# Performance work log

Hardware: AMD Instinct MI355X
Metric: run time of the kernel (lower is better)

The kernel has to match this reference:

```python
import math
import jax, jax.numpy as jnp
from jax import lax

D_MODEL = 1024
BATCH = 16
SEQ = 256
DEPTH = 4
DEC_BATCH = 8
DEC_SEQ = 1024
PAST_LEN = 512

GRID_W = 64
D_BRANCH = D_MODEL // 2
S5_GROUP = 16
S5_GROUPS = D_BRANCH // S5_GROUP
S5_STATE = 64
N_DIR = 2
DH = 64
N_HEADS = D_BRANCH // (2 * DH)
DV = 2 * DH
POOL_WINDOWS = (2, 4, 8, 16)
POOL_GROUP = D_BRANCH // len(POOL_WINDOWS)
D_FF = ((8 * D_MODEL // 3 + 255) // 256) * 256
N_MOD = 9
N_BRANCH = 3
IN_W = 5 * D_BRANCH + N_BRANCH * D_MODEL
SPLITS = [D_BRANCH, 2 * D_BRANCH, 3 * D_BRANCH, 4 * D_BRANCH, 5 * D_BRANCH]
ROPE_BASE = 10000.0
EPS = 1e-6
Q_BLOCK = 128
DENSE_MAX_KEYS = 2048


def rmsnorm(x, g):
    xf = x.astype(jnp.float32)
    y = xf * lax.rsqrt(jnp.mean(xf * xf, axis=-1, keepdims=True) + EPS)
    return (y * g.astype(jnp.float32)).astype(x.dtype)


def swiglu(h, w_in, w_out):
    a, b = jnp.split(h @ w_in, 2, axis=-1)
    return (jax.nn.silu(a) * b) @ w_out


def adaln(cvec, w_mod, b_mod):
    m = jax.nn.silu(cvec) @ w_mod + b_mod
    return m.reshape(cvec.shape[0], 1, N_MOD, D_MODEL)


def axial_rope_tables(L):
    rows = L // GRID_W
    row = jnp.repeat(jnp.arange(rows, dtype=jnp.float32), GRID_W)
    col = jnp.tile(jnp.arange(GRID_W, dtype=jnp.float32), rows)
    n_freq = DH // 4
    inv = ROPE_BASE ** (-jnp.arange(n_freq, dtype=jnp.float32) / n_freq)
    ar = row[:, None] * inv
    ac = col[:, None] * inv
    return jnp.cos(ar), jnp.sin(ar), jnp.cos(ac), jnp.sin(ac)


def apply_rope(x, tabs):
    cr, sr, cc, sc = [t[None, :, None, None, :].astype(x.dtype) for t in tabs]

    def rot(y, cs, sn):
        y1, y2 = jnp.split(y, 2, axis=-1)
        return jnp.concatenate([y1 * cs - y2 * sn, y2 * cs + y1 * sn], axis=-1)

    xr, xc = jnp.split(x, 2, axis=-1)
    return jnp.concatenate([rot(xr, cr, sr), rot(xc, cc, sc)], axis=-1)


def cmul(ar, ai, br, bi):
    return ar * br - ai * bi, ar * bi + ai * br


def scan_combine(e1, e2):
    a1r, a1i, b1r, b1i = e1
    a2r, a2i, b2r, b2i = e2
    ar, ai = cmul(a2r, a2i, a1r, a1i)
    br, bi = cmul(a2r, a2i, b1r, b1i)
    return ar, ai, br + b2r, bi + b2i


def s5_mixer(u, lam_re, lam_im, log_dt, b_re, b_im, c_re, c_im, d_skip, w_glu, h0):
    f32 = jnp.float32
    bsz, L, _ = u.shape
    uf = u.astype(f32).reshape(bsz, L, S5_GROUPS, S5_GROUP)
    y = uf * d_skip.astype(f32).reshape(S5_GROUPS, S5_GROUP)
    finals = []
    for d in range(N_DIR):
        lr = lam_re[d].astype(f32)
        li = lam_im[d].astype(f32)
        dt = jnp.exp(log_dt[d].astype(f32))[:, None]
        mag = jnp.exp(lr * dt)
        abr = mag * jnp.cos(li * dt)
        abi = mag * jnp.sin(li * dt)
        den = lr * lr + li * li
        nr = abr - 1.0
        kr = (nr * lr + abi * li) / den
        ki = (abi * lr - nr * li) / den
        br = b_re[d].astype(f32)
        bi = b_im[d].astype(f32)
        bbr = kr[..., None] * br - ki[..., None] * bi
        bbi = kr[..., None] * bi + ki[..., None] * br
        xr = jnp.einsum('blgc,gpc->blgp', uf, bbr)
        xi = jnp.einsum('blgc,gpc->blgp', uf, bbi)
        ar = jnp.broadcast_to(abr, xr.shape)
        ai = jnp.broadcast_to(abi, xi.shape)
        cum_r, cum_i, hr, hi = lax.associative_scan(scan_combine, (ar, ai, xr, xi), axis=1, reverse=(d == 1))
        if h0 is None:
            end = L - 1 if d == 0 else 0
            finals.append(jnp.stack([hr[:, end], hi[:, end]], axis=1))
        else:
            h0r = h0[:, d, 0].astype(f32)[:, None]
            h0i = h0[:, d, 1].astype(f32)[:, None]
            hr = hr + cum_r * h0r - cum_i * h0i
            hi = hi + cum_r * h0i + cum_i * h0r
        y = y + jnp.einsum('gcp,blgp->blgc', c_re[d].astype(f32), hr) - jnp.einsum('gcp,blgp->blgc', c_im[d].astype(f32), hi)
    y = jax.nn.gelu(y.reshape(bsz, L, D_BRANCH)).astype(u.dtype)
    y = y * jax.nn.sigmoid(y @ w_glu)
    final = jnp.stack(finals, axis=1).astype(u.dtype) if h0 is None else None
    return y, final


def diff_attention(q, keys, vals, lam, lam_init, g):
    bsz, Lq = q.shape[0], q.shape[1]
    scale = DH ** -0.5

    def attend(qb):
        s = jnp.einsum('bqhmd,bkhmd->bhmqk', qb, keys).astype(jnp.float32) * scale
        p = jax.nn.softmax(s, axis=-1)
        a = (p[:, :, 0] - lam * p[:, :, 1]).astype(vals.dtype)
        return jnp.einsum('bhqk,bkhe->bqhe', a, vals)

    if keys.shape[1] >= DENSE_MAX_KEYS:
        nb = Lq // Q_BLOCK
        qb = jnp.moveaxis(q.reshape(bsz, nb, Q_BLOCK, N_HEADS, 2, DH), 1, 0)
        o = lax.map(attend, qb)
        o = jnp.moveaxis(o, 0, 1).reshape(bsz, Lq, N_HEADS, DV)
    else:
        o = attend(q)
    o = rmsnorm(o, g) * (1.0 - lam_init)
    return o.reshape(bsz, Lq, N_HEADS * DV)


def pool_mixer(z, w_pool, scale):
    bsz, L, _ = z.shape
    zf = z.astype(jnp.float32).reshape(bsz, L, len(POOL_WINDOWS), POOL_GROUP)
    cs = jnp.concatenate([jnp.zeros_like(zf[:, :1]), jnp.cumsum(zf, axis=1)], axis=1)
    t = jnp.arange(L)
    outs = []
    for gi, w in enumerate(POOL_WINDOWS):
        lo = jnp.clip(t - w // 2, 0, L)
        hi = jnp.clip(t - w // 2 + w, 0, L)
        csg = cs[:, :, gi]
        mean = (csg[:, hi] - csg[:, lo]) / (hi - lo).astype(jnp.float32)[None, :, None]
        outs.append(mean - zf[:, :, gi])
    pooled = jnp.stack(outs, axis=2).astype(z.dtype)
    y = jnp.einsum('blgc,gcd->blgd', pooled, w_pool).reshape(bsz, L, D_BRANCH)
    return y * scale


def token_mixer(h, lp, layer_idx, ctx):
    bsz, L, _ = h.shape
    u, q, k, v, z, g = jnp.split(h @ lp['w_in'], SPLITS, axis=-1)
    q = q.reshape(bsz, L, N_HEADS, 2, DH)
    k = k.reshape(bsz, L, N_HEADS, 2, DH)
    v = v.reshape(bsz, L, N_HEADS, DV)
    f32 = jnp.float32
    lam_init = 0.8 - 0.6 * math.exp(-0.3 * layer_idx)
    lam = (jnp.exp(jnp.sum(lp['lam_q1'].astype(f32) * lp['lam_k1'].astype(f32)))
           - jnp.exp(jnp.sum(lp['lam_q2'].astype(f32) * lp['lam_k2'].astype(f32))) + lam_init)
    s5_args = (lp['lam_re'], lp['lam_im'], lp['log_dt'], lp['b_re'], lp['b_im'], lp['c_re'], lp['c_im'], lp['d_skip'], lp['w_glu'])
    if ctx is None:
        ya, s_fin = s5_mixer(u, *s5_args, None)
        yb = diff_attention(q, k, v, lam, lam_init, lp['attn_norm_g'])
        new = (k, v, s_fin)
    else:
        k_ctx, v_ctx, s_ctx = ctx
        tabs = axial_rope_tables(L)
        q = apply_rope(q, tabs)
        k = apply_rope(k, tabs)
        ya, _ = s5_mixer(u, *s5_args, s_ctx)
        yb = diff_attention(q, jnp.concatenate([k, k_ctx], axis=1), jnp.concatenate([v, v_ctx], axis=1),
                            lam, lam_init, lp['attn_norm_g'])
        new = None
    yc = pool_mixer(z, lp['w_pool'], lp['pool_scale'])
    ys = jnp.stack([ya, yb, yc], axis=2)
    gates = jax.nn.sigmoid(g.reshape(bsz, L, N_BRANCH, D_MODEL))
    merged = jnp.sum(gates * jnp.einsum('blnc,ncd->blnd', ys, lp['w_branch']), axis=2)
    return merged @ lp['w_out'], new


def trunk_layer(x, mod, lp, layer_idx, ctx):
    ng = lp['norm_g']
    n = rmsnorm(x, ng[0]) * (1.0 + mod[..., 1, :]) + mod[..., 0, :]
    x = x + 0.5 * mod[..., 2, :] * swiglu(n, lp['w_ffn_in'][0], lp['w_ffn_out'][0])
    n = rmsnorm(x, ng[1]) * (1.0 + mod[..., 4, :]) + mod[..., 3, :]
    y, new = token_mixer(n, lp, layer_idx, ctx)
    x = x + mod[..., 5, :] * y
    n = rmsnorm(x, ng[2]) * (1.0 + mod[..., 7, :]) + mod[..., 6, :]
    x = x + 0.5 * mod[..., 8, :] * swiglu(n, lp['w_ffn_in'][1], lp['w_ffn_out'][1])
    return x, new


def setup_inputs(seed: int = 0) -> dict:
    key = jax.random.key(seed)
    keys = list(jax.random.split(key, 40))
    f32 = jnp.float32

    def nrm(shape, s):
        return jax.random.normal(keys.pop(), shape, f32) * s

    G, P = S5_GROUPS, S5_STATE
    return {
        'x_prompt': nrm((BATCH, SEQ, D_MODEL), 1.0),
        'x_sample': nrm((DEC_BATCH, DEC_SEQ, D_MODEL), 1.0),
        'cache_k': nrm((DEC_BATCH, DEPTH, PAST_LEN, N_HEADS, 2, DH), 1.0),
        'cache_v': nrm((DEC_BATCH, DEPTH, PAST_LEN, N_HEADS, DV), 1.0),
        'state_ssm': nrm((DEC_BATCH, DEPTH, N_DIR, 2, G, P), 0.3),
        'c': nrm((DEC_BATCH, D_MODEL), 1.0),
        'c_ctx': nrm((D_MODEL,), 1.0),
        'norm_g': 1.0 + nrm((DEPTH, 3, D_MODEL), 0.02),
        'w_mod': nrm((DEPTH, D_MODEL, N_MOD * D_MODEL), 0.3 * D_MODEL ** -0.5),
        'b_mod': nrm((DEPTH, N_MOD * D_MODEL), 0.02),
        'w_ffn_in': nrm((DEPTH, 2, D_MODEL, 2 * D_FF), D_MODEL ** -0.5),
        'w_ffn_out': nrm((DEPTH, 2, D_FF, D_MODEL), D_FF ** -0.5),
        'w_in': nrm((DEPTH, D_MODEL, IN_W), D_MODEL ** -0.5),
        'ssm_lam_re': -0.5 + nrm((DEPTH, N_DIR, G, P), 0.01),
        'ssm_lam_im': jnp.pi * jnp.arange(P, dtype=f32) + nrm((DEPTH, N_DIR, G, P), 0.01),
        'ssm_log_dt': jax.random.uniform(keys.pop(), (DEPTH, N_DIR, G), f32, math.log(1e-3), math.log(1e-1)),
        'ssm_b_re': nrm((DEPTH, N_DIR, G, P, S5_GROUP), (2 * S5_GROUP) ** -0.5),
        'ssm_b_im': nrm((DEPTH, N_DIR, G, P, S5_GROUP), (2 * S5_GROUP) ** -0.5),
        'ssm_c_re': nrm((DEPTH, N_DIR, G, S5_GROUP, P), 0.5),
        'ssm_c_im': nrm((DEPTH, N_DIR, G, S5_GROUP, P), 0.5),
        'ssm_d': nrm((DEPTH, D_BRANCH), 0.5),
        'w_glu': nrm((DEPTH, D_BRANCH, D_BRANCH), D_BRANCH ** -0.5),
        'lam_q1': nrm((DEPTH, DH), 0.1),
        'lam_k1': nrm((DEPTH, DH), 0.1),
        'lam_q2': nrm((DEPTH, DH), 0.1),
        'lam_k2': nrm((DEPTH, DH), 0.1),
        'attn_norm_g': 1.0 + nrm((DEPTH, DV), 0.02),
        'w_pool': nrm((DEPTH, len(POOL_WINDOWS), POOL_GROUP, POOL_GROUP), POOL_GROUP ** -0.5),
        'pool_scale': 1.0 + nrm((DEPTH, D_BRANCH), 0.02),
        'w_branch': nrm((DEPTH, N_BRANCH, D_BRANCH, D_MODEL), D_BRANCH ** -0.5),
        'w_out': nrm((DEPTH, D_MODEL, D_MODEL), D_MODEL ** -0.5),
        'final_norm_g': 1.0 + nrm((D_MODEL,), 0.02),
    }


def reference(x_prompt, x_sample, cache_k, cache_v, state_ssm, c, c_ctx, norm_g, w_mod, b_mod, w_ffn_in, w_ffn_out,
              w_in, ssm_lam_re, ssm_lam_im, ssm_log_dt, ssm_b_re, ssm_b_im, ssm_c_re, ssm_c_im, ssm_d, w_glu,
              lam_q1, lam_k1, lam_q2, lam_k2, attn_norm_g, w_pool, pool_scale, w_branch, w_out, final_norm_g):
    xp = x_prompt
    xs = x_sample
    new_k, new_v, new_s = [], [], []
    for l in range(DEPTH):
        lp = dict(norm_g=norm_g[l], w_ffn_in=w_ffn_in[l], w_ffn_out=w_ffn_out[l], w_in=w_in[l],
                  lam_re=ssm_lam_re[l], lam_im=ssm_lam_im[l], log_dt=ssm_log_dt[l],
# ... rest of the reference not shown
```

## Files before the change

### kernel.hip

```cpp
#include <hip/hip_runtime.h>
#include <hip/hip_cooperative_groups.h>
#include <cstdio>
namespace cg = cooperative_groups;

#ifndef COOP
#define COOP 1
#endif

#define LAS __attribute__((address_space(3)))
#define GAS __attribute__((address_space(1)))
typedef unsigned short bf16_t;
typedef short bf16x8 __attribute__((ext_vector_type(8)));
typedef short s16x4 __attribute__((ext_vector_type(4)));
typedef float f32x2 __attribute__((ext_vector_type(2)));
typedef float f32x4 __attribute__((ext_vector_type(4)));
typedef float f32x16 __attribute__((ext_vector_type(16)));
typedef unsigned u32x4 __attribute__((ext_vector_type(4)));
typedef unsigned u32x2 __attribute__((ext_vector_type(2)));
typedef __bf16 nbf16x2 __attribute__((ext_vector_type(2)));
#define DI __device__ __forceinline__

constexpr int T_CTX = 4096, T_ALL = 12288, DM = 1024, DFF = 2816, INW = 5632, NPH = 50;
constexpr size_t OFF_X = 0;
constexpr size_t OFF_N = OFF_X + 50331648;
// ... 12 lines not shown
constexpr size_t OFF_AT = OFF_CM + 1048576;
constexpr size_t OFF_ROPE = OFF_AT + 131072;
constexpr size_t OFF_LAM = OFF_ROPE + 262144;
constexpr size_t OFF_W = OFF_LAM + 256;
constexpr size_t W_FI = 0;
constexpr size_t W_FO = W_FI + 11534336;
constexpr size_t W_IN = W_FO + 5767168;
constexpr size_t W_GLU = W_IN + 5767168;
constexpr size_t W_BR = W_GLU + 262144;
constexpr size_t W_OUT = W_BR + 1572864;
constexpr size_t W_P = W_OUT + 1048576;
constexpr size_t W_LAYER = W_P + 65536;
constexpr size_t OFF_BAR = OFF_W + 4 * W_LAYER * 2;
constexpr size_t WS_END = OFF_BAR + 16384;
constexpr int LDS_BYTES = 131072;

struct Params {
  const float* in[32];
  float* out;
  unsigned char* ws;
  int ph_lo, ph_hi;
};
struct InTab { const Params* pp; __device__ __forceinline__ const float* operator[](int i) const { asm volatile("" : "+s"(i)); return pp->in[i]; } };
struct Ctx { InTab in; float* out; unsigned char* ws; };

DI int opaque_tid() { int t = threadIdx.x; asm volatile("" : "+v"(t)); return t; }
DI unsigned pk2(float lo, float hi) { f32x2 v = {lo, hi}; nbf16x2 b = __builtin_convertvector(v, nbf16x2); return __builtin_bit_cast(unsigned, b); }
DI float gldf(const float* p) { return *(const GAS float*)p; }
DI void gstf(float* p, float v) { *(GAS float*)p = v; }
DI float bf2f(unsigned short b) { return __uint_as_float(((unsigned)b) << 16); }
DI float bflo(unsigned u) { return __uint_as_float(u << 16); }
DI float bfhi(unsigned u) { return __uint_as_float(u & 0xffff0000u); }
DI float sigmoidf_(float x) { return __builtin_amdgcn_rcpf(1.f + __expf(-x)); }
DI float wave_sum(float v) {
#pragma unroll
  for (int o = 1; o < 64; o <<= 1) v += __shfl_xor(v, o);
  return v;
}
#define LDS_WAIT() asm volatile("s_waitcnt lgkmcnt(0)" ::: "memory")

namespace pg8 {
constexpr int BM = 256, BK = 64, HALF = 128, HTB = HALF * BK * 2, NXCD = 8, WGM = 8;
DI int lds_byte(int r, int c) { const int st = (r >> 4) * 2 + (c >> 5), rr = r & 15, cc = c & 31, ob = rr * 64 + cc * 2; return st * 1024 + (ob ^ (((ob >> 9) & 1) << 5)); }
DI void stage_rc(int b, int& R, int& C) { const int st = b / 1024, sb = b % 1024, swz = sb ^ (((sb >> 9) & 1) << 5); R = (st >> 1) * 16 + swz / 64; C = (st & 1) * 32 + (swz % 64) / 2; }
struct Unit { int pm, pn; };
struct Gemm { const bf16_t* A; const bf16_t* Bt; int M, N, K; };
struct StaticOrder {
  int nM, nN, nwg, G, c;
  DI void init(int M, int N, int G_, int c_) { nM = M / BM; nN = N / BM; nwg = nM * nN; G = G_; c = c_; }
  DI bool next(int i, Unit& u) const {
    const long L = (long)i * G + c; if (L >= nwg) return false;
    int wgid = (int)L; { const int q = nwg / NXCD, r = nwg % NXCD, xcd = wgid % NXCD, off = wgid / NXCD; wgid = (xcd < r ? xcd * (q + 1) : r * (q + 1) + (xcd - r) * q) + off; }
    const int nig = WGM * nN, gid = wgid / nig, fm = gid * WGM, gsz = (nM - fm) < WGM ? (nM - fm) : WGM;
    u.pm = fm + ((wgid % nig) % gsz); u.pn = (wgid % nig) / gsz; return true;
  }
};
struct BranchOrder {
  int G, c;
  DI bool next(int i, Unit& u) const { const int tile = (i / 3) * G + c; if (tile >= 192) return false; const int n = i % 3; u.pm = n * 48 + (tile >> 2); u.pn = n * 4 + (tile & 3); return true; }
};

template <class Epi, class Sched>
DI void gemm_phase(LAS unsigned char* lds, const Gemm g, const Sched& S, const Epi& E) {
  const int tid = opaque_tid(), wid = __builtin_amdgcn_readfirstlane(tid >> 6), lane = tid & 63, wr = wid >> 2, wc = wid & 3, fr = lane & 15, fq = lane >> 4;
  const int K = g.K, nt = K / BK;
  unsigned voffA[2], voffB[2];
#pragma unroll
  for (int i = 0; i < 2; ++i) { int R, C; stage_rc(tid * 16 + i * 8192, R, C); voffA[i] = (unsigned)(R * K + C) * 2u; voffB[i] = voffA[i]; }
  const size_t kstep = (size_t)(BK * 2);
  const size_t hstep = (size_t)HALF * K * 2;
  const size_t tstep = 2 * hstep;
  const unsigned ldsw = (unsigned)wid * 1024u;
  const int aoff = lds_byte(wr * 64 + fr, fq * 8), boff = lds_byte(wc * 32 + fr, fq * 8);
#define PG8_SA(b, h) (((b) * 2 + (h)) * HTB)
#define PG8_SB(b, h) ((4 + (b) * 2 + (h)) * HTB)
#define PG8_STAGE(bufoff, gbase, voff) do { _Pragma("unroll") for (int _i = 0; _i < 2; ++_i) \
    __builtin_amdgcn_global_load_lds((const unsigned*)((const char*)(gbase) + (voff)[_i]), (LAS unsigned*)(lds + (bufoff) + ldsw + _i * 8192), 16, 0, 0); } while (0)
#define PG8_LDA(dst, b, h) do { _Pragma("unroll") for (int m = 0; m < 4; ++m) _Pragma("unroll") for (int k = 0; k < 2; ++k) dst[m][k] = *(const LAS bf16x8*)(lds + PG8_SA(b, h) + aoff + m * 2048 + k * 1024); } while (0)
#define PG8_LDB(dst, b, h) do { _Pragma("unroll") for (int n = 0; n < 2; ++n) _Pragma("unroll") for (int k = 0; k < 2; ++k) dst[n][k] = *(const LAS bf16x8*)(lds + PG8_SB(b, h) + boff + n * 2048 + k * 1024); } while (0)
#define PG8_MMA(ai, bj, At, Bt) do { __builtin_amdgcn_s_setprio(1); _Pragma("unroll") for (int m = 0; m < 4; ++m) _Pragma("unroll") for (int n = 0; n < 2; ++n) _Pragma("unroll") for (int k = 0; k < 2; ++k) \
    acc[ai][bj][m][n] = __builtin_amdgcn_mfma_f32_16x16x32_bf16(Bt[n][k], At[m][k], acc[ai][bj][m][n], 0, 0, 0); __builtin_amdgcn_s_setprio(0); } while (0)
#define PG8_WAIT_V(n) asm volatile("s_waitcnt vmcnt(" #n ")" ::: "memory")
#define PG8_WAIT_L(n) asm volatile("s_waitcnt lgkmcnt(" #n ")" ::: "memory")
#define PG8_BAR __builtin_amdgcn_s_barrier()
#define PG8_SCHED __builtin_amdgcn_sched_barrier(0)
  Unit cur, nxt; int ui = 0;
  if (!S.next(0, cur)) return;
// ... 271 lines not shown
    u32x4 o; o.x = pk2(s[0 * 33], s[1 * 33]); o.y = pk2(s[2 * 33], s[3 * 33]); o.z = pk2(s[4 * 33], s[5 * 33]); o.w = pk2(s[6 * 33], s[7 * 33]);
    int dr = n0 + n;
    if (t.swiglu) { const int isb = dr >= DFF, hh = isb ? dr - DFF : dr; dr = (hh >> 7) * 256 + isb * 128 + (hh & 127); }
    *(GAS u32x4*)(t.WT + (size_t)dr * t.K + k0 + 8 * c) = o;
  }
  LDS_WAIT();
}
DI TrItem tr_decode(const Ctx& p, int it) {
  constexpr int I_FI = 16 * 176, I_FO = 44 * 32, I_IN = 16 * 176, I_GLU = 8 * 16, I_BR = 8 * 32, I_OUT = 16 * 32, I_P = 2 * 4;
  constexpr int I_LAYER = 2 * I_FI + 2 * I_FO + I_IN + I_GLU + 3 * I_BR + I_OUT + 4 * I_P;
  const int l = it / I_LAYER; int r = it % I_LAYER;
  bf16_t* wl = (bf16_t*)(p.ws + OFF_W) + (size_t)l * W_LAYER;
  TrItem t;
  if (r < 2 * I_FI) { const int s = r / I_FI; t = TrItem{p.in[10] + (size_t)(l * 2 + s) * 1024 * 5632, wl + W_FI + (size_t)s * 5632 * 1024, 1024, 5632, 1, r % I_FI}; return t; } r -= 2 * I_FI;
  if (r < 2 * I_FO) { const int s = r / I_FO; t = TrItem{p.in[11] + (size_t)(l * 2 + s) * 2816 * 1024, wl + W_FO + (size_t)s * 1024 * 2816, 2816, 1024, 0, r % I_FO}; return t; } r -= 2 * I_FO;
  if (r < I_IN) { t = TrItem{p.in[12] + (size_t)l * 1024 * 5632, wl + W_IN, 1024, 5632, 0, r}; return t; } r -= I_IN;
  if (r < I_GLU) { t = TrItem{p.in[21] + (size_t)l * 512 * 512, wl + W_GLU, 512, 512, 0, r}; return t; } r -= I_GLU;
  if (r < 3 * I_BR) { const int s = r / I_BR; t = TrItem{p.in[29] + (size_t)(l * 3 + s) * 512 * 1024, wl + W_BR + (size_t)s * 1024 * 512, 512, 1024, 0, r % I_BR}; return t; } r -= 3 * I_BR;
  if (r < I_OUT) { t = TrItem{p.in[30] + (size_t)l * 1024 * 1024, wl + W_OUT, 1024, 1024, 0, r}; return t; } r -= I_OUT;
  { const int s = r / I_P; t = TrItem{p.in[27] + (size_t)(l * 4 + s) * 128 * 128, wl + W_P + (size_t)s * 128 * 128, 128, 128, 0, r % I_P}; return t; }
}
constexpr int TR_ITEMS = 4 * (2 * 16 * 176 + 2 * 44 * 32 + 16 * 176 + 8 * 16 + 3 * 8 * 32 + 16 * 32 + 4 * 2 * 4);

DI void prep_phase(const Ctx& p, LAS unsigned char* lds) {
  const int tid = opaque_tid(), lane = tid & 63, wave = tid >> 6;
  unsigned char* ws = p.ws;
  for (int item = blockIdx.x; item < 144; item += gridDim.x) {
    const int l = item / 36, jc = item % 36;
    LAS float* sc = (LAS float*)lds;
    LAS float* red = sc + 9 * 1024;
    for (int i = tid; i < 9 * 1024; i += 512) { const int r = i >> 10, k = i & 1023; const float v = r < 8 ? gldf(p.in[5] + r * 1024 + k) : gldf(p.in[6] + k); sc[i] = v * sigmoidf_(v); }
    __syncthreads();
    const int j0 = jc * 256 + lane * 4;
    const float* w = p.in[8] + (size_t)l * 1024 * 9216 + (size_t)(wave * 128) * 9216 + j0;
    f32x4 acc[9];
#pragma unroll
    for (int r = 0; r < 9; ++r) acc[r] = (f32x4){0.f, 0.f, 0.f, 0.f};
    const LAS float* s0 = sc + wave * 128;
#pragma unroll 8
    for (int k = 0; k < 128; ++k) {
      const f32x4 wv = *(const GAS f32x4*)(w + (size_t)k * 9216);
#pragma unroll
      for (int r = 0; r < 9; ++r) acc[r] += wv * s0[r * 1024 + k];
    }
#pragma unroll
    for (int r = 0; r < 9; ++r) *(LAS f32x4*)(red + (wave * 9 + r) * 256 + lane * 4) = acc[r];
    __syncthreads();
    for (int o = tid; o < 9 * 256; o += 512) {
      const int r = o >> 8, col = o & 255; float s = 0.f;
#pragma unroll
      for (int w8 = 0; w8 < 8; ++w8) s += red[(w8 * 9 + r) * 256 + col];
      gstf((float*)(ws + OFF_MOD) + ((size_t)l * 9 + r) * 9216 + jc * 256 + col, s + gldf(p.in[9] + l * 9216 + jc * 256 + col));
    }
    __syncthreads();
  }
  {
    LAS float* scr = (LAS float*)(lds + wave * 8448);
    const int gw = blockIdx.x * 8 + wave, NGW = gridDim.x * 8;
    if (gw < TR_ITEMS) {
      TrItem cur = tr_decode(p, gw); float va[32], vb[32];
      tr_load(cur, lane, va);
      for (int it = gw; it < TR_ITEMS; it += 2 * NGW) {
        const bool h1 = it + NGW < TR_ITEMS, h2 = it + 2 * NGW < TR_ITEMS;
        TrItem nx = cur;
        if (h1) { nx = tr_decode(p, it + NGW); tr_load(nx, lane, vb); }
        tr_finish(cur, lane, va, scr);
        if (h1) {
          if (h2) { cur = tr_decode(p, it + 2 * NGW); tr_load(cur, lane, va); }
          tr_finish(nx, lane, vb, scr);
        }
      }
    }
  }
  const size_t gt = (size_t)blockIdx.x * 512 + tid, GT = (size_t)gridDim.x * 512;
  for (size_t i0 = gt; i0 < 2 * 1048576; i0 += 4 * GT) {
    f32x4 a[4], b[4];
#pragma unroll
    for (int q = 0; q < 4; ++q) {
      const size_t i = i0 + q * GT; if (i >= 2 * 1048576) { a[q] = (f32x4){0.f, 0.f, 0.f, 0.f}; b[q] = a[q]; continue; }
      const int which = i >= 1048576; const size_t e = (i & 1048575) * 8;
      const float* src = (which ? p.in[3] : p.in[2]) + e;
      a[q] = *(const GAS f32x4*)src; b[q] = *(const GAS f32x4*)(src + 4);
    }
#pragma unroll
    for (int q = 0; q < 4; ++q) {
      const size_t i = i0 + q * GT; if (i >= 2 * 1048576) continue;
// ... 16 lines not shown
      *(GAS unsigned*)(bbp + (size_t)(64 + pI) * 16 + c) = pk2(kr * bi0 + ki * br0, kr * bi1 + ki * br1);
    }
    bf16_t* cmp = (bf16_t*)(ws + OFF_CM) + (size_t)ldg * 2048;
    for (int c = 0; c < 16; ++c) {
      const float cr = gldf(p.in[18] + ((size_t)ldg * 16 + c) * 64 + pI), ci = gldf(p.in[19] + ((size_t)ldg * 16 + c) * 64 + pI);
      *(GAS unsigned*)(cmp + (size_t)c * 128 + 2 * pI) = pk2(cr, -ci);
    }
  }
  for (size_t i = gt; i < 32768; i += GT) {
    const int pos = (int)(i >> 5), j = (int)(i & 31);
    const float inv = powf(10000.0f, -(float)(j & 15) / 16.0f);
    const float ang = (float)(j < 16 ? (pos >> 6) : (pos & 63)) * inv;
    float* rp = (float*)(ws + OFF_ROPE) + i * 2; gstf(rp, cosf(ang)); gstf(rp + 1, sinf(ang));
  }
  if (gt < 4) {
    const int l = (int)gt; float s1 = 0.f, s2 = 0.f;
    for (int k = 0; k < 64; ++k) { s1 += gldf(p.in[22] + l * 64 + k) * gldf(p.in[23] + l * 64 + k); s2 += gldf(p.in[24] + l * 64 + k) * gldf(p.in[25] + l * 64 + k); }
    const float lam_init = 0.8f - 0.6f * expf(-0.3f * (float)l);
    gstf((float*)(ws + OFF_LAM) + l, expf(s1) - expf(s2) + lam_init);
  }
}

DI void norm_phase(const Ctx& p, int layer, int sub, bool first, bool final_) {
  const int tid = opaque_tid(), lane = tid & 63, wave = tid >> 6;
  float* X = (float*)(p.ws + OFF_X); bf16_t* Nb = (bf16_t*)(p.ws + OFF_N);
  const int gw = blockIdx.x * 8 + wave, NGW = gridDim.x * 8;
  f32x4 vn[4];
  {
    const int row = gw < T_ALL ? gw : 0;
    const float* src = first ? (row < T_CTX ? p.in[0] + (size_t)row * DM : p.in[1] + (size_t)(row - T_CTX) * DM) : X + (size_t)row * DM;
#pragma unroll
    for (int j = 0; j < 4; ++j) vn[j] = ((const GAS f32x4*)src)[lane + 64 * j];
  }
  for (int row = gw; row < T_ALL; row += NGW) {
    f32x4 v[4]; float ss = 0.f;
#pragma unroll
    for (int j = 0; j < 4; ++j) { v[j] = vn[j]; ss += (v[j][0] * v[j][0] + v[j][1] * v[j][1]) + (v[j][2] * v[j][2] + v[j][3] * v[j][3]); }
    {
      const int rown = row + NGW < T_ALL ? row + NGW : row;
      const float* src = first ? (rown < T_CTX ? p.in[0] + (size_t)rown * DM : p.in[1] + (size_t)(rown - T_CTX) * DM) : X + (size_t)rown * DM;
#pragma unroll
      for (int j = 0; j < 4; ++j) vn[j] = ((const GAS f32x4*)src)[lane + 64 * j];
    }
    const float rstd = 1.0f / sqrtf(wave_sum(ss) * (1.f / DM) + 1e-6f);
    if (final_) {
      const float* g = p.in[31];
#pragma unroll
      for (int j = 0; j < 4; ++j) { const f32x4 gv = ((const GAS f32x4*)g)[lane + 64 * j]; ((GAS f32x4*)(p.out + (size_t)row * DM))[lane + 64 * j] = v[j] * rstd * gv; }
    } else {
      const int mrow = row < T_CTX ? 8 : ((row - T_CTX) >> 10);
      const float* md = (const float*)(p.ws + OFF_MOD) + ((size_t)layer * 9 + mrow) * 9216;
      const float* sh = md + (3 * sub) * 1024; const float* sc = md + (3 * sub + 1) * 1024; const float* g = p.in[7] + (size_t)(layer * 3 + sub) * DM;
#pragma unroll
      for (int j = 0; j < 4; ++j) {
        const f32x4 gv = ((const GAS f32x4*)g)[lane + 64 * j], sv = ((const GAS f32x4*)sc)[lane + 64 * j], hv = ((const GAS f32x4*)sh)[lane + 64 * j];
        const f32x4 y = v[j] * rstd * gv * (sv + 1.f) + hv;
        st_bf4(Nb + (size_t)row * DM + (lane + 64 * j) * 4, y);
        if (first) ((GAS f32x4*)(X + (size_t)row * DM))[lane + 64 * j] = v[j];
      }
    }
  }
}

DI s16x4 tr_read(unsigned lds_addr) { s16x4 r; asm volatile("ds_read_b64_tr_b16 %0, %1\n\ts_waitcnt lgkmcnt(0)" : "=&v"(r) : "v"(lds_addr) : "memory"); return r; }
#define MFMA32(a, b, c) __builtin_amdgcn_mfma_f32_32x32x16_bf16((a), (b), (c), 0, 0, 0)
#define MFMA16(a, b, c) __builtin_amdgcn_mfma_f32_16x16x32_bf16((a), (b), (c), 0, 0, 0)

DI void attn_item(const Ctx& p, int layer, bool lat, int seq, int head, int qblk, LAS unsigned char* lds) {
  const int tid = opaque_tid(), lane = tid & 63, wave = tid >> 6, r16 = lane & 15, g4 = lane >> 4;
  unsigned char* ws = p.ws;
  const bf16_t* Qg = (const bf16_t*)(ws + OFF_Q); const bf16_t* Kg = (const bf16_t*)(ws + OFF_K); const bf16_t* Vg = (const bf16_t*)(ws + OFF_V);
  const int tok0 = lat ? T_CTX + seq * 1024 : seq * 256;
  const int n_own = lat ? 16 : 4, n_tiles = lat ? 24 : 4;
  const bf16_t* Kc = (const bf16_t*)(ws + OFF_KC) + (size_t)(seq * 4 + layer) * 512 * 512;
  const bf16_t* Vc = (const bf16_t*)(ws + OFF_VC) + (size_t)(seq * 4 + layer) * 512 * 512;
  constexpr int RS = 272;
  LAS unsigned char* Kt = lds; LAS unsigned char* Vt = lds + 64 * RS;
  const int qtok = tok0 + qblk * 128 + wave * 16 + r16;
  bf16x8 Qf[2][2];
#pragma unroll
  for (int m = 0; m < 2; ++m)
#pragma unroll
    for (int kk = 0; kk < 2; ++kk) Qf[m][kk] = *(const GAS bf16x8*)(Qg + (size_t)qtok * 512 + head * 128 + m * 64 + g4 * 8 + 32 * kk);
  u32x4 kreg[2], vreg[2];
  auto issue = [&](int kt) {
    const bf16_t* kb; const bf16_t* vb;
    if (kt < n_own) { kb = Kg + (size_t)(tok0 + kt * 64) * 512 + head * 128; vb = Vg + (size_t)(tok0 + kt * 64) * 512 + head * 128; }
    else { kb = Kc + (size_t)((kt - n_own) * 64) * 512 + head * 128; vb = Vc + (size_t)((kt - n_own) * 64) * 512 + head * 128; }
#pragma unroll
    for (int i = 0; i < 2; ++i) { const int ci = tid + 512 * i, row = ci >> 4, part = ci & 15; kreg[i] = *(const GAS u32x4*)(kb + (size_t)row * 512 + part * 8); vreg[i] = *(const GAS u32x4*)(vb + (size_t)row * 512 + part * 8); }
  };
  issue(0);
// ... 66 lines not shown
    }
  }
  float l1 = lsum[0], l2 = lsum[1];
  l1 += __shfl_xor(l1, 16); l1 += __shfl_xor(l1, 32); l2 += __shfl_xor(l2, 16); l2 += __shfl_xor(l2, 32);
  const float lam = gldf((const float*)(ws + OFF_LAM) + layer);
  const float lam_init = 0.8f - 0.6f * expf(-0.3f * (float)layer);
  const float c1 = 1.f / l1, c2 = lam / l2;
  float ss = 0.f;
#pragma unroll
  for (int d = 0; d < 8; ++d) { const f32x4 o = O[0][d] * c1 - O[1][d] * c2; O[0][d] = o; ss += (o[0] * o[0] + o[1] * o[1]) + (o[2] * o[2] + o[3] * o[3]); }
  ss += __shfl_xor(ss, 16); ss += __shfl_xor(ss, 32);
  const float rn = (1.f - lam_init) / sqrtf(ss * (1.f / 128.f) + 1e-6f);
  const float* ag = p.in[26] + layer * 128;
  bf16_t* yb = (bf16_t*)(ws + OFF_YS) + (size_t)T_ALL * 512 + (size_t)qtok * 512 + head * 128;
#pragma unroll
  for (int d = 0; d < 8; ++d) {
    const int dv = 16 * d + 4 * g4;
    const f32x4 gv = *(const GAS f32x4*)(ag + dv);
    st_bf4(yb + dv, O[0][d] * rn * gv);
  }
}

DI void s5_item(const Ctx& p, int layer, bool lat, int pairIdx, int gsel, LAS unsigned char* lds) {
  const int tid = opaque_tid(), lane = tid & 63, wave = __builtin_amdgcn_readfirstlane(tid >> 6), r32 = lane & 31, h = lane >> 5;
  unsigned char* ws = p.ws;
  const int d = wave & 1, g = lat ? gsel : gsel * 4 + (wave >> 1), chunk = lat ? (wave >> 1) : 0;
  const int L = lat ? 1024 : 256;
  constexpr int nt = 16;
  const int seq0 = pairIdx * 2;
  const int tb0 = (lat ? T_CTX + seq0 * 1024 : seq0 * 256) + chunk * 256;
  const int ldg = (layer * 2 + d) * 32 + g;
  const float* at = (const float*)(ws + OFF_AT) + (size_t)ldg * 128;
  const float a0r = gldf(at + r32 * 2), a0i = gldf(at + r32 * 2 + 1), a1r = gldf(at + (r32 + 32) * 2), a1i = gldf(at + (r32 + 32) * 2 + 1);
  float h0r = 0.f, h0i = 0.f, h1r = 0.f, h1i = 0.f;
  if (lat) {
    const float* st = p.in[4] + ((size_t)(((seq0 + h) * 4 + layer) * 2 + d) * 2) * 2048 + g * 64;
    h0r = gldf(st + r32); h1r = gldf(st + r32 + 32); h0i = gldf(st + 2048 + r32); h1i = gldf(st + 2048 + r32 + 32);
  }
  bf16x8 BBf[4], Cmf[4];
  {
    const bf16_t* bb = (const bf16_t*)(ws + OFF_BB) + (size_t)ldg * 2048;
    const bf16_t* cm = (const bf16_t*)(ws + OFF_CM) + (size_t)ldg * 2048;
#pragma unroll
    for (int b = 0; b < 4; ++b) { BBf[b] = *(const GAS bf16x8*)(bb + (size_t)(b * 32 + r32) * 16 + h * 8); Cmf[b] = *(const GAS bf16x8*)(cm + (size_t)(lane & 15) * 128 + (lane >> 4) * 8 + 32 * b); }
  }
  const bf16_t* U = (const bf16_t*)(ws + OFF_UH);
  float* YP = (float*)(ws + OFF_YP);
// ... 129 lines not shown
    }
    const u32x4 z = zz[W / 2];
    u32x4 o;
    o.x = pk2(s[0] * inv - bflo(z.x), s[1] * inv - bfhi(z.x)); o.y = pk2(s[2] * inv - bflo(z.y), s[3] * inv - bfhi(z.y));
    o.z = pk2(s[4] * inv - bflo(z.z), s[5] * inv - bfhi(z.z)); o.w = pk2(s[6] * inv - bflo(z.w), s[7] * inv - bfhi(z.w));
    Af[kk] = __builtin_bit_cast(bf16x8, o);
  }
  const bf16_t* Wp = (const bf16_t*)(ws + OFF_W) + (size_t)layer * W_LAYER + W_P + (size_t)g * 16384;
  bf16_t* yc = (bf16_t*)(ws + OFF_YS) + (size_t)2 * T_ALL * 512;
#pragma unroll
  for (int nb = 0; nb < 4; ++nb) {
    f32x16 acc;
#pragma unroll
    for (int i = 0; i < 16; ++i) acc[i] = 0.f;
#pragma unroll
    for (int kk = 0; kk < 8; ++kk) { const bf16x8 Bf = *(const GAS bf16x8*)(Wp + (size_t)(nb * 32 + r32) * 128 + h * 8 + 16 * kk); acc = MFMA32(Af[kk], Bf, acc); }
    const int dcol = g * 128 + nb * 32 + r32;
    const float sc = gldf(p.in[28] + layer * 512 + dcol);
#pragma unroll
    for (int i = 0; i < 16; ++i) { const int row = 8 * (i >> 2) + 4 * h + (i & 3); *(GAS bf16_t*)(yc + (size_t)(t0 + row) * 512 + dcol) = (bf16_t)(pk2(acc[i] * sc, 0.f) & 0xffffu); }
  }
}
DI void pool_item(const Ctx& p, int layer, int item) {
  const int tid = opaque_tid(), lane = tid & 63, wave = __builtin_amdgcn_readfirstlane(tid >> 6);
  const int wi = item * 8 + wave, tt = wi >> 2, g = wi & 3, t0 = tt * 32;
  if (g == 0) pool_body<2>(p, layer, 0, t0, lane);
  else if (g == 1) pool_body<4>(p, layer, 1, t0, lane);
  else if (g == 2) pool_body<8>(p, layer, 2, t0, lane);
  else pool_body<16>(p, layer, 3, t0, lane);
}

DI void mixer_item(const Ctx& p, int layer, int it, LAS unsigned char* lds) {
  if (it < 128) s5_item(p, layer, true, it >> 5, it & 31, lds);
  else if (it < 192) { const int j = it - 128; s5_item(p, layer, false, j >> 3, j & 7, lds); }
  else if (it < 448) { const int j = it - 192; attn_item(p, layer, true, j >> 5, (j >> 3) & 3, j & 7, lds); }
  else if (it < 576) { const int j = it - 448; attn_item(p, layer, false, j >> 3, (j >> 1) & 3, j & 1, lds); }
  else pool_item(p, layer, it - 576);
}
DI void mixer_phase(const Ctx& p, int layer, LAS unsigned char* lds) {
  constexpr int NIT = 576 + 192;
  const int Gd = gridDim.x, w = blockIdx.x;
  for (int r = 0;; ++r) {
    const int it = r * Gd + ((r & 1) ? Gd - 1 - w : w);
    if (r * Gd >= NIT) break;
    if (it < NIT) mixer_item(p, layer, it, lds);
  }
}

#define XB_TMO      128
#define XB_XCNT(j)  (256  + 64 * (j))
#define XB_XSUB(j)  (1280 + 64 * (j))
#define XB_XGEN(j)  (2304 + 64 * (j))
#define XB_TOP      3328
#define XB_TOPGEN   3392
#define XCD_BAR_WORDS 3456
#define XB_SPIN_CAP (1u << 22)
DI unsigned xb_ld(unsigned* p)              { return __hip_atomic_load(p, __ATOMIC_RELAXED, __HIP_MEMORY_SCOPE_AGENT); }
DI unsigned xb_add(unsigned* p, unsigned v) { return __hip_atomic_fetch_add(p, v, __ATOMIC_RELAXED, __HIP_MEMORY_SCOPE_AGENT); }
DI unsigned xb_xcc_id() { return (unsigned)__builtin_amdgcn_s_getreg((3 << 11) | 20) & 0xFu; }
#define XB_SPIN(cond, bar) do { unsigned _sp = 0; while (cond) { __builtin_amdgcn_s_sleep(1); \
    if ((++_sp & 255u) == 0u) { if (xb_ld(&(bar)[XB_TMO])) break; if (_sp > XB_SPIN_CAP) { atomicAdd(&(bar)[XB_TMO], 1u); break; } } } } while (0)
struct XcdBarrier { unsigned* bar; unsigned x; volatile LAS unsigned* st; };
DI XcdBarrier xcd_barrier_post(unsigned* bar, volatile LAS unsigned* st) {
  XcdBarrier b; b.bar = bar; b.x = xb_xcc_id(); b.st = st;
  if (threadIdx.x == 0) (void)xb_add(&bar[XB_XCNT(b.x)], 1u);
  return b;
}
DI void xcd_barrier_complete(unsigned* bar, unsigned x, unsigned& nloc, unsigned& nx) {
  const unsigned G = gridDim.x * gridDim.y * gridDim.z;
  unsigned sum, cnt, mine, sp = 0u;
  for (;;) {
    sum = 0u; cnt = 0u; mine = 0u;
#pragma unroll
    for (unsigned j = 0; j < 16; ++j) { const unsigned c = xb_ld(&bar[XB_XCNT(j)]); sum += c; cnt += (c > 0u) ? 1u : 0u; mine = (j == x) ? c : mine; }
    if (sum == G) break;
    __builtin_amdgcn_s_sleep(1);
    if ((++sp & 255u) == 0u) { if (xb_ld(&bar[XB_TMO])) break; if (sp > XB_SPIN_CAP) { atomicAdd(&bar[XB_TMO], 1u); break; } }
  }
  nloc = mine > 0u ? mine : 1u; nx = cnt > 0u ? cnt : 1u;
}
DI void xcd_barrier(const XcdBarrier& b) {
  asm volatile("s_waitcnt vmcnt(0)" ::: "memory");
  __syncthreads();
  if (threadIdx.x == 0) {
    unsigned* bar = b.bar;
    __builtin_amdgcn_s_waitcnt(0);
    unsigned nloc = b.st[0], nx = b.st[1];
    if (nloc == 0u) { xcd_barrier_complete(bar, b.x, nloc, nx); b.st[0] = nloc; b.st[1] = nx; }
    const unsigned old = xb_add(&bar[XB_XSUB(b.x)], 1u);
    const unsigned gen = old / nloc;
    if (old + 1u == (gen + 1u) * nloc) {
      __builtin_amdgcn_fence(__ATOMIC_RELEASE, "agent");
      asm volatile("s_waitcnt vmcnt(0)" ::: "memory");
      const unsigned og = xb_add(&bar[XB_TOP], 1u);
      const unsigned tg = og / nx;
      if (og + 1u == (tg + 1u) * nx) xb_add(&bar[XB_TOPGEN], 1u);
      else XB_SPIN(xb_ld(&bar[XB_TOPGEN]) == tg, bar);
      __builtin_amdgcn_fence(__ATOMIC_ACQUIRE, "agent");
      xb_add(&bar[XB_XGEN(b.x)], 1u);
      asm volatile("s_waitcnt vmcnt(0)" ::: "memory");
    } else {
      XB_SPIN(xb_ld(&bar[XB_XGEN(b.x)]) == gen, bar);
      __builtin_amdgcn_fence(__ATOMIC_ACQUIRE, "agent");
      asm volatile("s_waitcnt vmcnt(0)" ::: "memory");
    }
  }
  __syncthreads();
}

__global__ void __launch_bounds__(512, 2) fwd_megakernel(Params p0) {
  extern __shared__ __attribute__((aligned(16))) unsigned char shm[];
  LAS unsigned char* lds = (LAS unsigned char*)shm;
  const int G = gridDim.x, c = blockIdx.x;
  __shared__ uint4 xb_words;
  if (threadIdx.x == 0) xb_words = make_uint4(0u, 0u, 0u, 0u);
  __syncthreads();
  const XcdBarrier xb = xcd_barrier_post((unsigned*)(p0.ws + OFF_BAR), (volatile LAS unsigned*)&xb_words);
  for (int phi = p0.ph_lo; phi < p0.ph_hi; ++phi) {
    int ph = phi; asm volatile("" : "+s"(ph));
    Ctx p; p.in.pp = &p0; p.out = p0.out; p.ws = p0.ws;
    asm volatile("" : "+s"(p.out)); asm volatile("" : "+s"(p.ws));
    unsigned char* ws = p.ws;
    if (ph == 0) prep_phase(p, lds);
    else if (ph == NPH - 1) norm_phase(p, 0, 0, false, true);
    else {
      const int layer = (ph - 1) / 12, s = (ph - 1) % 12;
      const bf16_t* wl = (const bf16_t*)(ws + OFF_W) + (size_t)layer * W_LAYER;
      const float* modl = (const float*)(ws + OFF_MOD) + (size_t)layer * 9 * 9216;
      bf16_t* Nb = (bf16_t*)(ws + OFF_N); bf16_t* UH = (bf16_t*)(ws + OFF_UH); float* X = (float*)(ws + OFF_X);
      if (s == 0) norm_phase(p, layer, 0, layer == 0, false);
      else if (s == 3) norm_phase(p, layer, 1, false, false);
      else if (s == 9) norm_phase(p, layer, 2, false, false);
      else if (s == 1 || s == 10) {
        const int f = s == 10;
        pg8::Gemm g{Nb, wl + W_FI + (size_t)f * 5632 * 1024, T_ALL, 5632, 1024};
        pg8::StaticOrder S; S.init(g.M, g.N, G, c);
        EpiSwiglu E{UH};
        pg8::gemm_phase(lds, g, S, E);
      } else if (s == 2 || s == 11) {
        const int f = s == 11;
        pg8::Gemm g{UH, wl + W_FO + (size_t)f * 1024 * 2816, T_ALL, 1024, 2816};
        pg8::StaticOrder S; S.init(g.M, g.N, G, c);
        EpiResid E{X, modl, f ? 8 : 2, 0.5f};
        pg8::gemm_phase(lds, g, S, E);
      } else if (s == 4) {
        pg8::Gemm g{Nb, wl + W_IN, T_ALL, 5632, 1024};
        pg8::StaticOrder S; S.init(g.M, g.N, G, c);
        EpiWin E{UH, (bf16_t*)(ws + OFF_Q), (bf16_t*)(ws + OFF_K), (bf16_t*)(ws + OFF_V), p.out + 12582912, p.out + 12582912 + 8388608, (const float*)(ws + OFF_ROPE), layer};
        pg8::gemm_phase(lds, g, S, E);
      } else if (s == 5) {
        mixer_phase(p, layer, lds);
      } else if (s == 6) {
        pg8::Gemm g{(const bf16_t*)(ws + OFF_YA), wl + W_GLU, T_ALL, 512, 512};
        pg8::StaticOrder S; S.init(g.M, g.N, G, c);
        EpiGlu E{(const bf16_t*)(ws + OFF_YA), (bf16_t*)(ws + OFF_YS)};
        pg8::gemm_phase(lds, g, S, E);
      } else if (s == 7) {
        pg8::Gemm g{(const bf16_t*)(ws + OFF_YS), wl + W_BR, 3 * T_ALL, 3072, 512};
        pg8::BranchOrder S{G, c};
        EpiBranch E{UH, (float*)(ws + OFF_YP), Nb};
        pg8::gemm_phase(lds, g, S, E);
      } else if (s == 8) {
        pg8::Gemm g{Nb, wl + W_OUT, T_ALL, 1024, 1024};
        pg8::StaticOrder S; S.init(g.M, g.N, G, c);
        EpiResid E{X, modl, 5, 1.0f};
        pg8::gemm_phase(lds, g, S, E);
      }
    }
    if (phi + 1 < p0.ph_hi) { if (phi == p0.ph_lo) cg::this_grid().sync(); else xcd_barrier(xb); }
  }
}

extern "C" void kernel_launch(void* const* d_in, const int* in_sizes, int n_in, void* d_out, int out_size, void* d_ws, size_t ws_size, hipStream_t stream) {
  static int grid = 0;
  if (grid == 0) {
    int dev = 0, cus = 0, per_cu = 0;
    hipGetDevice(&dev);
    hipDeviceGetAttribute(&cus, hipDeviceAttributeMultiprocessorCount, dev);
    if (hipFuncSetAttribute((const void*)fwd_megakernel, hipFuncAttributeMaxDynamicSharedMemorySize, LDS_BYTES) != hipSuccess) fprintf(stderr, "hipFuncSetAttribute failed\n");
    hipOccupancyMaxActiveBlocksPerMultiprocessor(&per_cu, (const void*)fwd_megakernel, 512, LDS_BYTES);
    if (per_cu < 1) { fprintf(stderr, "occupancy query gave %d\n", per_cu); per_cu = 1; }
    (void)hipGetLastError();
    grid = cus * per_cu;
    if (ws_size < WS_END) fprintf(stderr, "workspace too small: %zu\n", ws_size);
  }
  if (hipMemsetAsync((unsigned char*)d_ws + OFF_BAR, 0, 16384, stream) != hipSuccess) fprintf(stderr, "memset failed\n");
  Params p{};
  for (int i = 0; i < 32; ++i) p.in[i] = (const float*)d_in[i];
  p.out = (float*)d_out; p.ws = (unsigned char*)d_ws;
// ... 13 lines not shown
```

Before: 4.520 ms.

## Defer per-layer weight transposition into FFN-in phases of previous layer

The prep phase now converts only layer 0's weights, and the conversion for layer l+1 is split into two slices run at the start of the two FFN-in GEMM phases of layer l. Blocks beyond the first 32 do this conversion before joining the GEMM. The intent is to shorten the serial prep phase and hide weight conversion behind existing phases. Thread index is also derived from a wave-uniform wave id plus mbcnt instead of threadIdx.x. This adds imbalance, since some blocks start the GEMM late, and it relies on each layer's weights being ready before the barrier that precedes their use.

Result: no change. 4.489 ms (-0.7%).

```diff
diff --git a/kernel.hip b/kernel.hip
--- a/kernel.hip
+++ b/kernel.hip
@@ -58,9 +58,9 @@
   int ph_lo, ph_hi;
 };
 struct InTab { const Params* pp; __device__ __forceinline__ const float* operator[](int i) const { asm volatile("" : "+s"(i)); return pp->in[i]; } };
-struct Ctx { InTab in; float* out; unsigned char* ws; };
-
-DI int opaque_tid() { int t = threadIdx.x; asm volatile("" : "+v"(t)); return t; }
+struct Ctx { InTab in; float* out; unsigned char* ws; int wv; };
+
+DI int opaque_tid(int wv) { int t = wv * 64 + (int)__builtin_amdgcn_mbcnt_hi(~0u, __builtin_amdgcn_mbcnt_lo(~0u, 0u)); asm volatile("" : "+v"(t)); return t; }
 DI unsigned pk2(float lo, float hi) { f32x2 v = {lo, hi}; nbf16x2 b = __builtin_convertvector(v, nbf16x2); return __builtin_bit_cast(unsigned, b); }
 DI float gldf(const float* p) { return *(const GAS float*)p; }
 DI void gstf(float* p, float v) { *(GAS float*)p = v; }
@@ -97,8 +97,8 @@
 };
 
 template <class Epi, class Sched>
-DI void gemm_phase(LAS unsigned char* lds, const Gemm g, const Sched& S, const Epi& E) {
-  const int tid = opaque_tid(), wid = __builtin_amdgcn_readfirstlane(tid >> 6), lane = tid & 63, wr = wid >> 2, wc = wid & 3, fr = lane & 15, fq = lane >> 4;
+DI void gemm_phase(LAS unsigned char* lds, const Gemm g, const Sched& S, const Epi& E, int wv) {
+  const int tid = opaque_tid(wv), wid = __builtin_amdgcn_readfirstlane(tid >> 6), lane = tid & 63, wr = wid >> 2, wc = wid & 3, fr = lane & 15, fq = lane >> 4;
   const int K = g.K, nt = K / BK;
   unsigned voffA[2], voffB[2];
 #pragma unroll
@@ -416,8 +416,22 @@
 }
 constexpr int TR_ITEMS = 4 * (2 * 16 * 176 + 2 * 44 * 32 + 16 * 176 + 8 * 16 + 3 * 8 * 32 + 16 * 32 + 4 * 2 * 4);
 
+DI void tr_slice(const Ctx& p, LAS unsigned char* lds, int layer, int part) {
+  const int tid = opaque_tid(p.wv), lane = tid & 63, wave = tid >> 6;
+  const int G = gridDim.x, first = G > 64 ? 32 : 0;
+  if ((int)blockIdx.x < first) return;
+  constexpr int IL = TR_ITEMS / 4;
+  const int lo = layer * IL + (part * IL) / 2, hi = layer * IL + ((part + 1) * IL) / 2;
+  LAS float* scr = (LAS float*)(lds + wave * 8448);
+  float va[32];
+  for (int it = lo + ((int)blockIdx.x - first) * 8 + wave; it < hi; it += (G - first) * 8) {
+    const TrItem t = tr_decode(p, it);
+    tr_load(t, lane, va);
+    tr_finish(t, lane, va, scr);
+  }
+}
 DI void prep_phase(const Ctx& p, LAS unsigned char* lds) {
-  const int tid = opaque_tid(), lane = tid & 63, wave = tid >> 6;
+  const int tid = opaque_tid(p.wv), lane = tid & 63, wave = tid >> 6;
   unsigned char* ws = p.ws;
   for (int item = blockIdx.x; item < 144; item += gridDim.x) {
     const int l = item / 36, jc = item % 36;
@@ -451,11 +465,12 @@
   {
     LAS float* scr = (LAS float*)(lds + wave * 8448);
     const int gw = blockIdx.x * 8 + wave, NGW = gridDim.x * 8;
-    if (gw < TR_ITEMS) {
+    constexpr int TR0 = TR_ITEMS / 4;
+    if (gw < TR0) {
       TrItem cur = tr_decode(p, gw); float va[32], vb[32];
       tr_load(cur, lane, va);
-      for (int it = gw; it < TR_ITEMS; it += 2 * NGW) {
-        const bool h1 = it + NGW < TR_ITEMS, h2 = it + 2 * NGW < TR_ITEMS;
+      for (int it = gw; it < TR0; it += 2 * NGW) {
+        const bool h1 = it + NGW < TR0, h2 = it + 2 * NGW < TR0;
         TrItem nx = cur;
         if (h1) { nx = tr_decode(p, it + NGW); tr_load(nx, lane, vb); }
         tr_finish(cur, lane, va, scr);
@@ -518,7 +533,7 @@
 }
 
 DI void norm_phase(const Ctx& p, int layer, int sub, bool first, bool final_) {
-  const int tid = opaque_tid(), lane = tid & 63, wave = tid >> 6;
+  const int tid = opaque_tid(p.wv), lane = tid & 63, wave = tid >> 6;
   float* X = (float*)(p.ws + OFF_X); bf16_t* Nb = (bf16_t*)(p.ws + OFF_N);
   const int gw = blockIdx.x * 8 + wave, NGW = gridDim.x * 8;
   f32x4 vn[4];
@@ -563,7 +578,7 @@
 #define MFMA16(a, b, c) __builtin_amdgcn_mfma_f32_16x16x32_bf16((a), (b), (c), 0, 0, 0)
 
 DI void attn_item(const Ctx& p, int layer, bool lat, int seq, int head, int qblk, LAS unsigned char* lds) {
-  const int tid = opaque_tid(), lane = tid & 63, wave = tid >> 6, r16 = lane & 15, g4 = lane >> 4;
+  const int tid = opaque_tid(p.wv), lane = tid & 63, wave = tid >> 6, r16 = lane & 15, g4 = lane >> 4;
   unsigned char* ws = p.ws;
   const bf16_t* Qg = (const bf16_t*)(ws + OFF_Q); const bf16_t* Kg = (const bf16_t*)(ws + OFF_K); const bf16_t* Vg = (const bf16_t*)(ws + OFF_V);
   const int tok0 = lat ? T_CTX + seq * 1024 : seq * 256;
@@ -676,7 +691,7 @@
 }
 
 DI void s5_item(const Ctx& p, int layer, bool lat, int pairIdx, int gsel, LAS unsigned char* lds) {
-  const int tid = opaque_tid(), lane = tid & 63, wave = __builtin_amdgcn_readfirstlane(tid >> 6), r32 = lane & 31, h = lane >> 5;
+  const int tid = opaque_tid(p.wv), lane = tid & 63, wave = __builtin_amdgcn_readfirstlane(tid >> 6), r32 = lane & 31, h = lane >> 5;
   unsigned char* ws = p.ws;
   const int d = wave & 1, g = lat ? gsel : gsel * 4 + (wave >> 1), chunk = lat ? (wave >> 1) : 0;
   const int L = lat ? 1024 : 256;
@@ -852,7 +867,7 @@
   }
 }
 DI void pool_item(const Ctx& p, int layer, int item) {
-  const int tid = opaque_tid(), lane = tid & 63, wave = __builtin_amdgcn_readfirstlane(tid >> 6);
+  const int tid = opaque_tid(p.wv), lane = tid & 63, wave = __builtin_amdgcn_readfirstlane(tid >> 6);
   const int wi = item * 8 + wave, tt = wi >> 2, g = wi & 3, t0 = tt * 32;
   if (g == 0) pool_body<2>(p, layer, 0, t0, lane);
   else if (g == 1) pool_body<4>(p, layer, 1, t0, lane);
@@ -890,9 +905,9 @@
 DI unsigned xb_xcc_id() { return (unsigned)__builtin_amdgcn_s_getreg((3 << 11) | 20) & 0xFu; }
 #define XB_SPIN(cond, bar) do { unsigned _sp = 0; while (cond) { __builtin_amdgcn_s_sleep(1); \
     if ((++_sp & 255u) == 0u) { if (xb_ld(&(bar)[XB_TMO])) break; if (_sp > XB_SPIN_CAP) { atomicAdd(&(bar)[XB_TMO], 1u); break; } } } } while (0)
-struct XcdBarrier { unsigned* bar; unsigned x; volatile LAS unsigned* st; };
+struct XcdBarrier { unsigned* bar; unsigned x; volatile LAS unsigned* st; int wv; };
 DI XcdBarrier xcd_barrier_post(unsigned* bar, volatile LAS unsigned* st) {
-  XcdBarrier b; b.bar = bar; b.x = xb_xcc_id(); b.st = st;
+  XcdBarrier b; b.bar = bar; b.x = xb_xcc_id(); b.st = st; b.wv = 0;
   if (threadIdx.x == 0) (void)xb_add(&bar[XB_XCNT(b.x)], 1u);
   return b;
 }
@@ -912,7 +927,7 @@
 DI void xcd_barrier(const XcdBarrier& b) {
   asm volatile("s_waitcnt vmcnt(0)" ::: "memory");
   __syncthreads();
-  if (threadIdx.x == 0) {
+  if (b.wv == 0 && __builtin_amdgcn_mbcnt_hi(~0u, __builtin_amdgcn_mbcnt_lo(~0u, 0u)) == 0u) {
     unsigned* bar = b.bar;
     __builtin_amdgcn_s_waitcnt(0);
     unsigned nloc = b.st[0], nx = b.st[1];
@@ -942,13 +957,14 @@
   extern __shared__ __attribute__((aligned(16))) unsigned char shm[];
   LAS unsigned char* lds = (LAS unsigned char*)shm;
   const int G = gridDim.x, c = blockIdx.x;
+  const int wv0 = __builtin_amdgcn_readfirstlane((int)threadIdx.x >> 6);
   __shared__ uint4 xb_words;
   if (threadIdx.x == 0) xb_words = make_uint4(0u, 0u, 0u, 0u);
   __syncthreads();
-  const XcdBarrier xb = xcd_barrier_post((unsigned*)(p0.ws + OFF_BAR), (volatile LAS unsigned*)&xb_words);
+  XcdBarrier xb = xcd_barrier_post((unsigned*)(p0.ws + OFF_BAR), (volatile LAS unsigned*)&xb_words); xb.wv = wv0;
   for (int phi = p0.ph_lo; phi < p0.ph_hi; ++phi) {
     int ph = phi; asm volatile("" : "+s"(ph));
-    Ctx p; p.in.pp = &p0; p.out = p0.out; p.ws = p0.ws;
+    Ctx p; p.in.pp = &p0; p.out = p0.out; p.ws = p0.ws; p.wv = wv0;
     asm volatile("" : "+s"(p.out)); asm volatile("" : "+s"(p.ws));
     unsigned char* ws = p.ws;
     if (ph == 0) prep_phase(p, lds);
@@ -963,38 +979,39 @@
       else if (s == 9) norm_phase(p, layer, 2, false, false);
       else if (s == 1 || s == 10) {
         const int f = s == 10;
+        if (layer < 3) { tr_slice(p, lds, layer + 1, f); __syncthreads(); }
         pg8::Gemm g{Nb, wl + W_FI + (size_t)f * 5632 * 1024, T_ALL, 5632, 1024};
         pg8::StaticOrder S; S.init(g.M, g.N, G, c);
         EpiSwiglu E{UH};
-        pg8::gemm_phase(lds, g, S, E);
+        pg8::gemm_phase(lds, g, S, E, p.wv);
       } else if (s == 2 || s == 11) {
         const int f = s == 11;
         pg8::Gemm g{UH, wl + W_FO + (size_t)f * 1024 * 2816, T_ALL, 1024, 2816};
         pg8::StaticOrder S; S.init(g.M, g.N, G, c);
         EpiResid E{X, modl, f ? 8 : 2, 0.5f};
-        pg8::gemm_phase(lds, g, S, E);
+        pg8::gemm_phase(lds, g, S, E, p.wv);
       } else if (s == 4) {
         pg8::Gemm g{Nb, wl + W_IN, T_ALL, 5632, 1024};
         pg8::StaticOrder S; S.init(g.M, g.N, G, c);
         EpiWin E{UH, (bf16_t*)(ws + OFF_Q), (bf16_t*)(ws + OFF_K), (bf16_t*)(ws + OFF_V), p.out + 12582912, p.out + 12582912 + 8388608, (const float*)(ws + OFF_ROPE), layer};
-        pg8::gemm_phase(lds, g, S, E);
+        pg8::gemm_phase(lds, g, S, E, p.wv);
       } else if (s == 5) {
         mixer_phase(p, layer, lds);
       } else if (s == 6) {
         pg8::Gemm g{(const bf16_t*)(ws + OFF_YA), wl + W_GLU, T_ALL, 512, 512};
         pg8::StaticOrder S; S.init(g.M, g.N, G, c);
         EpiGlu E{(const bf16_t*)(ws + OFF_YA), (bf16_t*)(ws + OFF_YS)};
-        pg8::gemm_phase(lds, g, S, E);
+        pg8::gemm_phase(lds, g, S, E, p.wv);
       } else if (s == 7) {
         pg8::Gemm g{(const bf16_t*)(ws + OFF_YS), wl + W_BR, 3 * T_ALL, 3072, 512};
         pg8::BranchOrder S{G, c};
         EpiBranch E{UH, (float*)(ws + OFF_YP), Nb};
-        pg8::gemm_phase(lds, g, S, E);
+        pg8::gemm_phase(lds, g, S, E, p.wv);
       } else if (s == 8) {
         pg8::Gemm g{Nb, wl + W_OUT, T_ALL, 1024, 1024};
         pg8::StaticOrder S; S.init(g.M, g.N, G, c);
         EpiResid E{X, modl, 5, 1.0f};
-        pg8::gemm_phase(lds, g, S, E);
+        pg8::gemm_phase(lds, g, S, E, p.wv);
       }
     }
     if (phi + 1 < p0.ph_hi) { if (phi == p0.ph_lo) cg::this_grid().sync(); else xcd_barrier(xb); }
```
